# Performance work log

Measured on AMD Instinct MI355X. Metric: run time of the kernel, lower is better.

## Reference

```python
"""Hybrid bidirectional encoder layer: macaron SwiGLU pair around a gated parallel token-mixing sub-layer
(dilated sliding-window attention mixture + FNet Fourier mixing + memory cross-attention), sandwich RMSNorm,
shared T5 relative-position bias table.

Inputs: x_prompt (BATCH, SEQ, D_MODEL), x_sample (DEC_BATCH, DEC_SEQ, D_MODEL),
        mem_prompt (BATCH, MEM_TOKENS, D_MODEL), mem_sample (DEC_BATCH, MEM_TOKENS, D_MODEL), weights.
Outputs: (y_prompt (BATCH, SEQ, D_MODEL), y_sample (DEC_BATCH, DEC_SEQ, D_MODEL)).
"""
import math
import jax, jax.numpy as jnp
from jax import lax

D_MODEL = 2048
BATCH = 16
SEQ = 2048
DEPTH = 1
DEC_BATCH = 4
DEC_SEQ = 4096

DILATED_GROUPS = ((128, 1), (512, 4), (2048, 16))
N_DIL_GROUPS = 3
GROUP_HEADS = 4
ATTN_HEAD_DIM = 128
ATTN_HEADS = N_DIL_GROUPS * GROUP_HEADS
ATTN_WIDTH = ATTN_HEADS * ATTN_HEAD_DIM
ATTN_OUT = GROUP_HEADS * ATTN_HEAD_DIM
FNET_GROUPS = 4
FNET_GROUP_DIM = 256
FNET_WIDTH = FNET_GROUPS * FNET_GROUP_DIM
MEM_TOKENS = 256
MEM_HEADS = 4
MEM_HEAD_DIM = 256
MEM_WIDTH = MEM_HEADS * MEM_HEAD_DIM
IN_WIDTH = 3 * ATTN_WIDTH + FNET_WIDTH + MEM_WIDTH
N_BRANCHES = 3
D_FF = 5632
N_BUCKETS = 32
MAX_EXACT = 8
REL_MAX_DIST = 1024
RMS_EPS = 1e-6
NEG_INF = -1e30


def _rms(x, g):
    xf = x.astype(jnp.float32)
    y = xf * lax.rsqrt(jnp.mean(xf * xf, axis=-1, keepdims=True) + RMS_EPS)
    return (y * g.astype(jnp.float32)).astype(x.dtype)


def _swiglu(h, w_in, w_out):
    a, b = jnp.split(h @ w_in, 2, axis=-1)
    return (jax.nn.silu(a) * b) @ w_out


def _t5_bucket(rel):
    half = N_BUCKETS // 2
    n = jnp.abs(rel)
    nf = jnp.maximum(n, 1).astype(jnp.float32)
    large = MAX_EXACT + (jnp.log(nf / MAX_EXACT) / math.log(REL_MAX_DIST / MAX_EXACT)
                         * (half - MAX_EXACT)).astype(jnp.int32)
    large = jnp.minimum(large, half - 1)
    return jnp.where(rel > 0, half, 0) + jnp.where(n < MAX_EXACT, n, large)


def _dilated_group(q, k, v, window, dil, bias_table):
    B, S, H, E = q.shape
    L = S // dil
    R = window // (2 * dil)
    nblk = -(-L // R)
    Lp = nblk * R

    def sub(t):
        return t.reshape(B, L, dil, H, E).transpose(0, 2, 1, 3, 4)

    qs = jnp.pad(sub(q), ((0, 0), (0, 0), (0, Lp - L), (0, 0), (0, 0))).reshape(B, dil, nblk, R, H, E)

    def key_blocks(t):
        tp = jnp.pad(sub(t), ((0, 0), (0, 0), (R, Lp - L + R), (0, 0), (0, 0)))
        tp = tp.reshape(B, dil, nblk + 2, R, H, E)
        return jnp.concatenate([tp[:, :, :-2], tp[:, :, 1:-1], tp[:, :, 2:]], axis=3)

    kb = key_blocks(k)
    vb = key_blocks(v)
    s_idx = jnp.arange(R)[:, None]
    t_idx = jnp.arange(3 * R)[None, :]
    delta = t_idx - R - s_idx
    bias = bias_table[_t5_bucket(delta * dil)].transpose(2, 0, 1).astype(jnp.float32)
    key_sub = jnp.arange(nblk)[:, None, None] * R - R + t_idx[None]
    valid = (jnp.abs(delta) <= R)[None] & (key_sub >= 0) & (key_sub < L)

    logits = jnp.einsum('bdnqhe,bdnkhe->bdnhqk', qs, kb).astype(jnp.float32) * (E ** -0.5) + bias
    logits = jnp.where(valid[:, None], logits, NEG_INF)
    m = jnp.max(logits, axis=-1, keepdims=True)
    p = jnp.exp(logits - m)
    den = jnp.sum(p, axis=-1, keepdims=True)
    o = jnp.einsum('bdnhqk,bdnkhe->bdnqhe', p / den, vb.astype(jnp.float32))
    lse = (m + jnp.log(den))[..., 0]
    o = o.reshape(B, dil, Lp, H, E)[:, :, :L].transpose(0, 2, 1, 3, 4).reshape(B, S, H, E)
    lse = lse.transpose(0, 1, 2, 4, 3).reshape(B, dil, Lp, H)[:, :, :L].transpose(0, 2, 1, 3).reshape(B, S, H)
    return o, lse


def _dilated_mixture(q, k, v, rel_bias):
    B, S = q.shape[:2]
    outs, lses = [], []
    for g, (window, dil) in enumerate(DILATED_GROUPS):
        o, lse = _dilated_group(q[:, :, g], k[:, :, g], v[:, :, g], window, dil,
                                rel_bias[:, g * GROUP_HEADS:(g + 1) * GROUP_HEADS])
        outs.append(o)
        lses.append(lse)
    alpha = jax.nn.softmax(jnp.stack(lses, axis=0), axis=0)
    o = jnp.sum(alpha[..., None] * jnp.stack(outs, axis=0), axis=0)
    return o.reshape(B, S, ATTN_OUT).astype(q.dtype)


def _fourier(u):
    B, S, _ = u.shape
    ug = u.reshape(B, S, FNET_GROUPS, FNET_GROUP_DIM).astype(jnp.float32)
    f = jnp.fft.fft2(ug, axes=(1, 3), norm="ortho").real
    return f.reshape(B, S, FNET_WIDTH).astype(u.dtype)


def _memory(q_m, mem, mem_norm, w_mem_kv):
    B, S, _ = q_m.shape
    M = mem.shape[1]
    kv = (_rms(mem, mem_norm) @ w_mem_kv).reshape(B, M, 2, MEM_HEADS, MEM_HEAD_DIM)
    q = q_m.reshape(B, S, MEM_HEADS, MEM_HEAD_DIM)
    logits = jnp.einsum('bshe,bmhe->bhsm', q, kv[:, :, 0]).astype(jnp.float32) * (MEM_HEAD_DIM ** -0.5)
    p = jax.nn.softmax(logits, axis=-1)
    o = jnp.einsum('bhsm,bmhe->bshe', p, kv[:, :, 1].astype(jnp.float32))
    return o.reshape(B, S, MEM_WIDTH).astype(q_m.dtype)


def _layer(x, mem, rel_bias, f1_pre, f1_wi, f1_wo, f1_post, mix_pre, mem_norm, w_in, w_mem_kv,
           w_gate, b_gate, w_pa, w_pf, w_pm, w_out, mix_post, f2_pre, f2_wi, f2_wo, f2_post):
    B, S, D = x.shape
    x = x + 0.5 * _rms(_swiglu(_rms(x, f1_pre), f1_wi, f1_wo), f1_post)
    h = _rms(x, mix_pre)
    z = h @ w_in
    qkv_a = z[..., :3 * ATTN_WIDTH].reshape(B, S, 3, N_DIL_GROUPS, GROUP_HEADS, ATTN_HEAD_DIM)
    u_f = z[..., 3 * ATTN_WIDTH:3 * ATTN_WIDTH + FNET_WIDTH]
    q_m = z[..., 3 * ATTN_WIDTH + FNET_WIDTH:]
    a = _dilated_mixture(qkv_a[:, :, 0], qkv_a[:, :, 1], qkv_a[:, :, 2], rel_bias)
    f = _fourier(u_f)
    m = _memory(q_m, mem, mem_norm, w_mem_kv)
    gates = jax.nn.sigmoid((h @ w_gate + b_gate).astype(jnp.float32)).astype(x.dtype).reshape(B, S, N_BRANCHES, D)
    merged = gates[:, :, 0] * (a @ w_pa) + gates[:, :, 1] * (f @ w_pf) + gates[:, :, 2] * (m @ w_pm)
    x = x + _rms(merged @ w_out, mix_post)
    x = x + 0.5 * _rms(_swiglu(_rms(x, f2_pre), f2_wi, f2_wo), f2_post)
    return x


def setup_inputs(seed: int = 0) -> dict:
    key = jax.random.key(seed)
    ks = jax.random.split(key, 32)
    f32 = jnp.float32

    def w(k, shape, fan_in):
        return jax.random.normal(k, shape, f32) * (fan_in ** -0.5)

    def gain(k):
        return 1.0 + 0.01 * jax.random.normal(k, (DEPTH, D_MODEL), f32)

    return {
        "x_prompt": jax.random.normal(ks[0], (BATCH, SEQ, D_MODEL), f32),
        "x_sample": jax.random.normal(ks[1], (DEC_BATCH, DEC_SEQ, D_MODEL), f32),
        "mem_prompt": jax.random.normal(ks[2], (BATCH, MEM_TOKENS, D_MODEL), f32),
        "mem_sample": jax.random.normal(ks[3], (DEC_BATCH, MEM_TOKENS, D_MODEL), f32),
        "rel_bias": 0.1 * jax.random.normal(ks[4], (N_BUCKETS, ATTN_HEADS), f32),
        "ffn1_norm_pre": gain(ks[5]),
        "ffn1_w_in": w(ks[6], (DEPTH, D_MODEL, 2 * D_FF), D_MODEL),
        "ffn1_w_out": w(ks[7], (DEPTH, D_FF, D_MODEL), D_FF),
        "ffn1_norm_post": gain(ks[8]),
        "mix_norm_pre": gain(ks[9]),
        "mem_norm": gain(ks[10]),
        "w_in": w(ks[11], (DEPTH, D_MODEL, IN_WIDTH), D_MODEL),
        "w_mem_kv": w(ks[12], (DEPTH, D_MODEL, 2 * MEM_WIDTH), D_MODEL),
        "w_gate": w(ks[13], (DEPTH, D_MODEL, N_BRANCHES * D_MODEL), D_MODEL),
        "b_gate": 0.01 * jax.random.normal(ks[14], (DEPTH, N_BRANCHES * D_MODEL), f32),
        "w_proj_attn": w(ks[15], (DEPTH, ATTN_OUT, D_MODEL), ATTN_OUT),
        "w_proj_fnet": w(ks[16], (DEPTH, FNET_WIDTH, D_MODEL), FNET_WIDTH),
        "w_proj_mem": w(ks[17], (DEPTH, MEM_WIDTH, D_MODEL), MEM_WIDTH),
        "w_out": w(ks[18], (DEPTH, D_MODEL, D_MODEL), D_MODEL),
        "mix_norm_post": gain(ks[19]),
        "ffn2_norm_pre": gain(ks[20]),
        "ffn2_w_in": w(ks[21], (DEPTH, D_MODEL, 2 * D_FF), D_MODEL),
        "ffn2_w_out": w(ks[22], (DEPTH, D_FF, D_MODEL), D_FF),
        "ffn2_norm_post": gain(ks[23]),
    }


def reference(x_prompt, x_sample, mem_prompt, mem_sample, rel_bias,
              ffn1_norm_pre, ffn1_w_in, ffn1_w_out, ffn1_norm_post,
              mix_norm_pre, mem_norm, w_in, w_mem_kv, w_gate, b_gate,
              w_proj_attn, w_proj_fnet, w_proj_mem, w_out, mix_norm_post,
              ffn2_norm_pre, ffn2_w_in, ffn2_w_out, ffn2_norm_post):
    y_prompt = x_prompt
    y_sample = x_sample
    for l in range(DEPTH):
        lw = (ffn1_norm_pre[l], ffn1_w_in[l], ffn1_w_out[l], ffn1_norm_post[l],
              mix_norm_pre[l], mem_norm[l], w_in[l], w_mem_kv[l], w_gate[l], b_gate[l],
              w_proj_attn[l], w_proj_fnet[l], w_proj_mem[l], w_out[l], mix_norm_post[l],
              ffn2_norm_pre[l], ffn2_w_in[l], ffn2_w_out[l], ffn2_norm_post[l])
        y_prompt = _layer(y_prompt, mem_prompt, rel_bias, *lw)
        y_sample = _layer(y_sample, mem_sample, rel_bias, *lw)
    return (y_prompt, y_sample)
```

## Files before the change

### kernel.hip

```cpp
#include <hip/hip_runtime.h>
#include <hip/hip_cooperative_groups.h>
#include <cstdio>
#include <cstdint>
namespace cg = cooperative_groups;

#ifndef MK_COOP
#define MK_COOP 1
#endif

#define LAS __attribute__((address_space(3)))
typedef unsigned short bf16_t;
typedef short bf16x8 __attribute__((ext_vector_type(8)));
typedef float f32x4 __attribute__((ext_vector_type(4)));
typedef float f32x16 __attribute__((ext_vector_type(16)));
typedef unsigned u32x4 __attribute__((ext_vector_type(4)));
typedef unsigned u32x2 __attribute__((ext_vector_type(2)));

constexpr int TT = 49152, DM = 2048, DFF = 5632, NIN = 6656, NGT = 6144, CH = 16384, NAFM = 2560;
constexpr int TP = 32768;
constexpr float RMS_EPS = 1e-6f;
constexpr float LOG2E = 1.4426950408889634f;
constexpr size_t MiB = 1u << 20;
constexpr size_t WS_W1U = 1 * MiB;
constexpr size_t WS_W1D = WS_W1U + 44 * MiB;
constexpr size_t WS_W2U = WS_W1D + 22 * MiB;
constexpr size_t WS_W2D = WS_W2U + 44 * MiB;
constexpr size_t WS_WIN = WS_W2D + 22 * MiB;
constexpr size_t WS_WG = WS_WIN + 26 * MiB;
constexpr size_t WS_WKV = WS_WG + 24 * MiB;
constexpr size_t WS_WP = WS_WKV + 8 * MiB;
constexpr size_t WS_WO = WS_WP + 10 * MiB;
constexpr size_t WS_XN = WS_WO + 8 * MiB;
constexpr size_t WS_H = WS_XN + 192 * MiB;
constexpr size_t WS_ZG = WS_H;
constexpr size_t WS_AFM = WS_ZG + 208 * MiB;
constexpr size_t WS_YT = WS_AFM + 80 * MiB;
constexpr size_t WS_LSE = WS_YT + 64 * MiB;
constexpr size_t WS_DS2 = WS_LSE + 1 * MiB;
constexpr size_t WS_DS4 = WS_DS2 + 16 * MiB;
constexpr size_t WS_D256 = WS_DS4 + 64 * MiB;
constexpr size_t WS_MEMN = WS_D256 + 1 * MiB;
constexpr size_t WS_KV = WS_MEMN + 20 * MiB;
constexpr size_t WS_END = WS_H + 528 * MiB;
static_assert(WS_KV + 20 * MiB <= WS_END, "overlay map");

constexpr int LDS_BYTES = 139264;

__device__ __forceinline__ unsigned cvt_pk_bf16(float lo, float hi) { unsigned r; asm volatile("v_cvt_pk_bf16_f32 %0, %1, %2" : "=v"(r) : "v"(lo), "v"(hi)); return r; }
__device__ __forceinline__ float bf_lo(unsigned u) { return __uint_as_float(u << 16); }
__device__ __forceinline__ float bf_hi(unsigned u) { return __uint_as_float(u & 0xffff0000u); }
__device__ __forceinline__ float wave_sum(float v) {
#pragma unroll
    for (int o = 1; o < 64; o <<= 1) v += __shfl_xor(v, o);
    return v;
}
__device__ __forceinline__ float sigmoidf_(float x) { return __builtin_amdgcn_rcpf(1.0f + __builtin_amdgcn_exp2f(-x * LOG2E)); }

namespace pg8 {
constexpr int BM = 256, BK = 64, HALF = 128, HTB = HALF * BK * 2, STAGE_BYTES = 8 * HTB, NXCD = 8, WGM = 8;
__host__ __device__ __forceinline__ int lds_byte(int r, int c) { const int st = (r >> 4) * 2 + (c >> 5), rr = r & 15, cc = c & 31, ob = rr * 64 + cc * 2; return st * 1024 + (ob ^ (((ob >> 9) & 1) << 5)); }
__host__ __device__ __forceinline__ void stage_rc(int b, int& R, int& C) { const int st = b / 1024, sb = b % 1024, swz = sb ^ (((sb >> 9) & 1) << 5); R = (st >> 1) * 16 + swz / 64; C = (st & 1) * 32 + (swz % 64) / 2; }
__host__ __device__ __forceinline__ int perm32(int rho) { const int n = rho >> 4, i = rho & 15; return 8 * (i >> 2) + 4 * n + (i & 3); }

struct Unit { const char* A; const char* B; bf16_t* C; const bf16_t* C2; int nt; int aux; };
struct PN { int pm, pn; };
struct StaticOrder {
    int nM, nN, nwg, G, c;
    __device__ void init(int M, int N, int G_, int c_) { nM = M / BM; nN = N / BM; nwg = nM * nN; G = G_; c = c_; }
    __device__ bool next(int i, PN& u) const {
        const long L = (long)i * G + c; if (L >= nwg) return false;
        int wgid = (int)L; { const int q = nwg / NXCD, r = nwg % NXCD, xcd = wgid % NXCD, off = wgid / NXCD; wgid = (xcd < r ? xcd * (q + 1) : r * (q + 1) + (xcd - r) * q) + off; }
        const int nig = WGM * nN, gid = wgid / nig, fm = gid * WGM, gsz = (nM - fm) < WGM ? (nM - fm) : WGM;
        u.pm = fm + ((wgid % nig) % gsz); u.pn = (wgid % nig) / gsz; return true;
    }
};

template <int ACT> struct EpiStore {
    int ldc; const float* bias;
    __device__ __forceinline__ void operator()(const f32x4 (&acc)[2][2][4][2], const Unit& u, int wr, int wc, int fr, int fq) const {
        bf16_t* base = u.C + (size_t)(wr * 64 + fr) * ldc + wc * 32 + 8 * fq;
        f32x4 bv[2][2];
        if (ACT == 1) {
// ... 158 lines not shown
    __device__ __forceinline__ bool next(int i, pg8::Unit& u) const {
        const int L = i * G + c; if (L >= nunits) return false;
        const int lg = (S == 4096) ? 4 : 3; const int pn = L & ((1 << lg) - 1); int t = L >> lg; const int pm = t & 1; t >>= 1; const int g = t & 3; const int b = t >> 2;
        u.A = D + (size_t)pm * 256 * 256 * 2; u.B = Z + ((size_t)(b * S + pn * 256) * NIN + 4608 + g * 256) * 2;
        u.C = Yt + (size_t)(b * 1024 + g * 256) * (2 * S) + (size_t)pm * S + pn * 256; u.C2 = nullptr; u.nt = 4; u.aux = 0; return true; }
};
struct SchedF2 {
    const char* DS; const char* Yt; bf16_t* AFM; int S, nunits, G, c;
    __device__ __forceinline__ bool next(int i, pg8::Unit& u) const {
        const int L = i * G + c; if (L >= nunits) return false;
        const int lg = (S == 4096) ? 4 : 3; const int pn = L & 3; const int t = L >> 2; const int pm = t & ((1 << lg) - 1); const int b = t >> lg;
        u.A = DS + (size_t)pm * 256 * (2 * S) * 2; u.B = Yt + (size_t)(b * 1024 + pn * 256) * (2 * S) * 2;
        u.C = AFM + (size_t)(b * S + pm * 256) * NAFM + 512 + pn * 256; u.C2 = nullptr; u.nt = (2 * S) >> 6; u.aux = 0; return true; }
};
struct SchedP {
    pg8::StaticOrder so; const char* AFM; const char* WP; bf16_t* Gc;
    __device__ __forceinline__ bool next(int i, pg8::Unit& u) const {
        const int j = i / 3, b = i - 3 * j; pg8::PN p; if (!so.next(j, p)) return false;
        const int koff = (b == 0) ? 0 : (b == 1 ? 512 : 1536);
        u.A = AFM + ((size_t)p.pm * 256 * NAFM + koff) * 2; u.B = WP + ((size_t)p.pn * 256 * NAFM + koff) * 2;
        u.C = Gc + (size_t)p.pm * 256 * NGT + p.pn * 256; u.C2 = u.C + b * 2048; u.nt = (b == 0) ? 8 : 16; u.aux = b + 4 * (b * 2048 + p.pn * 256); return true; }
};

__device__ __forceinline__ void row_op(const bf16_t* y, const float* xin, float* xout, bf16_t* xn, const float* g_post, const float* g_pre, float cres, int lane) {
    float v[32];
#pragma unroll
    for (int j = 0; j < 4; ++j) { const int e0 = j * 512 + lane * 8; const f32x4 a = *(const f32x4*)(xin + e0), b = *(const f32x4*)(xin + e0 + 4);
#pragma unroll
        for (int e = 0; e < 4; ++e) { v[j * 8 + e] = a[e]; v[j * 8 + 4 + e] = b[e]; } }
    if (y) {
        float yv[32]; float ss = 0.f;
#pragma unroll
        for (int j = 0; j < 4; ++j) { const u32x4 w = *(const u32x4*)(y + j * 512 + lane * 8);
            yv[j * 8 + 0] = bf_lo(w.x); yv[j * 8 + 1] = bf_hi(w.x); yv[j * 8 + 2] = bf_lo(w.y); yv[j * 8 + 3] = bf_hi(w.y);
            yv[j * 8 + 4] = bf_lo(w.z); yv[j * 8 + 5] = bf_hi(w.z); yv[j * 8 + 6] = bf_lo(w.w); yv[j * 8 + 7] = bf_hi(w.w); }
#pragma unroll
        for (int i = 0; i < 32; ++i) ss += yv[i] * yv[i];
        ss = wave_sum(ss);
        const float rs = cres * (1.0f / sqrtf(ss * (1.0f / DM) + RMS_EPS));
#pragma unroll
        for (int j = 0; j < 4; ++j) { const int e0 = j * 512 + lane * 8; const f32x4 a = *(const f32x4*)(g_post + e0), b = *(const f32x4*)(g_post + e0 + 4);
#pragma unroll
            for (int e = 0; e < 4; ++e) { v[j * 8 + e] += yv[j * 8 + e] * rs * a[e]; v[j * 8 + 4 + e] += yv[j * 8 + 4 + e] * rs * b[e]; } }
    }
    if (xout) {
#pragma unroll
        for (int j = 0; j < 4; ++j) { const int e0 = j * 512 + lane * 8;
            *(f32x4*)(xout + e0) = (f32x4){v[j * 8 + 0], v[j * 8 + 1], v[j * 8 + 2], v[j * 8 + 3]};
            *(f32x4*)(xout + e0 + 4) = (f32x4){v[j * 8 + 4], v[j * 8 + 5], v[j * 8 + 6], v[j * 8 + 7]}; }
    }
    if (xn) {
        float ss = 0.f;
#pragma unroll
        for (int i = 0; i < 32; ++i) ss += v[i] * v[i];
        ss = wave_sum(ss);
        const float rs = 1.0f / sqrtf(ss * (1.0f / DM) + RMS_EPS);
#pragma unroll
        for (int j = 0; j < 4; ++j) { const int e0 = j * 512 + lane * 8; const f32x4 a = *(const f32x4*)(g_pre + e0), b = *(const f32x4*)(g_pre + e0 + 4);
            u32x4 w; w.x = cvt_pk_bf16(v[j * 8 + 0] * rs * a[0], v[j * 8 + 1] * rs * a[1]); w.y = cvt_pk_bf16(v[j * 8 + 2] * rs * a[2], v[j * 8 + 3] * rs * a[3]);
            w.z = cvt_pk_bf16(v[j * 8 + 4] * rs * b[0], v[j * 8 + 5] * rs * b[1]); w.w = cvt_pk_bf16(v[j * 8 + 6] * rs * b[2], v[j * 8 + 7] * rs * b[3]);
            *(u32x4*)(xn + e0) = w; }
    }
}

__device__ __forceinline__ void transpose_item(const float* W, int N, bf16_t* WT, int ldk, int koff, int row_off, int k0, int n0, LAS float* scr, int lane) {
#pragma unroll 8
    for (int i = 0; i < 32; ++i) { const int kk = 2 * i + (lane >> 5); scr[kk * 33 + (lane & 31)] = W[(size_t)(k0 + kk) * N + n0 + (lane & 31)]; }
    asm volatile("s_waitcnt lgkmcnt(0)" ::: "memory");
    const int c = lane & 7;
#pragma unroll
    for (int j = 0; j < 4; ++j) { const int n = (lane >> 3) + 8 * j; const LAS float* s = scr + (8 * c) * 33 + n;
        u32x4 o; o.x = cvt_pk_bf16(s[0 * 33], s[1 * 33]); o.y = cvt_pk_bf16(s[2 * 33], s[3 * 33]); o.z = cvt_pk_bf16(s[4 * 33], s[5 * 33]); o.w = cvt_pk_bf16(s[6 * 33], s[7 * 33]);
        *(u32x4*)(WT + (size_t)(row_off + n) * ldk + koff + k0 + 8 * c) = o; }
    asm volatile("s_waitcnt lgkmcnt(0)" ::: "memory");
}
__device__ __forceinline__ void convert_weight(const float* W, int K, int N, bf16_t* WT, int ldk, int koff, bool swiglu_perm, LAS float* scr, int gw, int ngw, int lane) {
    const int nblk = N / 32, nitems = (K / 64) * nblk;
    for (int it = gw; it < nitems; it += ngw) {
        const int kb = it / nblk, nb = it - kb * nblk, n0 = nb * 32;
        int row_off = n0;
        if (swiglu_perm) { const int half = (n0 >= DFF) ? 1 : 0; const int n1 = n0 - half * DFF; row_off = (n1 >> 7) * 256 + half * 128 + (n1 & 127); }
        transpose_item(W, N, WT, ldk, koff, row_off - 0, kb * 64, n0, scr, lane);
    }
}

__device__ __forceinline__ int crow(int r, int hi) { return (r & 3) + 8 * (r >> 2) + 4 * hi; }
__device__ __forceinline__ bf16x8 pack8(const f32x16& s, int b) {
    u32x4 w; w.x = cvt_pk_bf16(s[b + 0], s[b + 1]); w.y = cvt_pk_bf16(s[b + 2], s[b + 3]); w.z = cvt_pk_bf16(s[b + 4], s[b + 5]); w.w = cvt_pk_bf16(s[b + 6], s[b + 7]);
    return __builtin_bit_cast(bf16x8, w);
}
__device__ __forceinline__ void dil_attn_unit(bf16_t* z, float* lse, const LAS float* biasL, int S, int unit, int lane) {
    const int h12 = unit >> 9, w = unit & 511;
    const int g = h12 >> 2, sh = 2 * g, L = S >> sh;
    const int spb = S >> 5; const int b = w / spb, v = w - b * spb; const int nlb = L >> 5; const int r = v / nlb, lb = v - r * nlb; const int l0 = lb * 32;
    const int q = lane & 31, hi = lane >> 5; const int lq = l0 + q;
    const size_t seqbase = (size_t)b * S;
    bf16_t* qrow = z + (seqbase + ((size_t)lq << sh) + r) * NIN + h12 * 128;
    bf16x8 qf[8];
#pragma unroll
    for (int ks = 0; ks < 8; ++ks) qf[ks] = *(const bf16x8*)(qrow + ks * 16 + hi * 8);
    f32x16 o[4];
#pragma unroll
    for (int dt = 0; dt < 4; ++dt)
#pragma unroll
        for (int i = 0; i < 16; ++i) o[dt][i] = 0.f;
// ... 155 lines not shown
        if (nloc == 0u) { xcd_barrier_complete(bar, b.x, nloc, nx); b.st[0] = nloc; b.st[1] = nx; }
        const unsigned old = xb_add(&bar[XB_XSUB(b.x)], 1u);
        const unsigned gen = old / nloc;
        if (old + 1u == (gen + 1u) * nloc) {
            __builtin_amdgcn_fence(__ATOMIC_RELEASE, "agent");
            asm volatile("s_waitcnt vmcnt(0)" ::: "memory");
            const unsigned og = xb_add(&bar[XB_TOP], 1u);
            const unsigned tg = og / nx;
            if (og + 1u == (tg + 1u) * nx) xb_add(&bar[XB_TOPGEN], 1u);
            else XB_SPIN(xb_ld(&bar[XB_TOPGEN]) == tg, bar);
            __builtin_amdgcn_fence(__ATOMIC_ACQUIRE, "agent");
            xb_add(&bar[XB_XGEN(b.x)], 1u);
            asm volatile("s_waitcnt vmcnt(0)" ::: "memory");
        } else {
            XB_SPIN(xb_ld(&bar[XB_XGEN(b.x)]) == gen, bar);
            __builtin_amdgcn_fence(__ATOMIC_ACQUIRE, "agent");
            asm volatile("s_waitcnt vmcnt(0)" ::: "memory");
        }
    }
    __syncthreads();
}

struct Args { const float* in[24]; float* out; unsigned char* ws; int ph_lo, ph_hi, coop, pad; };
constexpr int N_PHASES = 28;

__global__ void __launch_bounds__(512, 2) mk_fwd(Args args) {
    extern __shared__ __attribute__((aligned(16))) unsigned char lds_raw[];
    LAS unsigned char* lds = (LAS unsigned char*)lds_raw;
    const int G = gridDim.x, bx = blockIdx.x;
    unsigned char* ws = args.ws;
    float* out = args.out;
    bf16_t* XN = (bf16_t*)(ws + WS_XN); bf16_t* Hb = (bf16_t*)(ws + WS_H);
    bf16_t* ZG = (bf16_t*)(ws + WS_ZG); bf16_t* AFM = (bf16_t*)(ws + WS_AFM); bf16_t* YT = (bf16_t*)(ws + WS_YT); float* LSE = (float*)(ws + WS_LSE);
    bf16_t* DS2 = (bf16_t*)(ws + WS_DS2); bf16_t* DS4 = (bf16_t*)(ws + WS_DS4); bf16_t* D256 = (bf16_t*)(ws + WS_D256);
    bf16_t* MEMN = (bf16_t*)(ws + WS_MEMN); bf16_t* KV = (bf16_t*)(ws + WS_KV);
#if MK_COOP
    cg::grid_group grid = cg::this_grid();
    volatile LAS unsigned* xst = (volatile LAS unsigned*)(lds + 131072 + 64);
    if (threadIdx.x < 2) xst[threadIdx.x] = 0u;
    __syncthreads();
    const XcdBarrier xbar = xcd_barrier_post((unsigned*)ws, xst);
#endif

#ifndef PROBE_DUP
#define PROBE_DUP 1000
#endif
    for (int pi = args.ph_lo; pi < args.ph_hi; ++pi) {
        const int ph = (pi <= PROBE_DUP) ? pi : pi - 1;
        int tid = threadIdx.x; asm volatile("" : "+v"(tid));
        const int lane = tid & 63, wave = __builtin_amdgcn_readfirstlane(tid >> 6);
        const int gw = bx * 8 + wave, ngw = G * 8;
        const bool mix = (ph >= 4 && ph < 25);
        const int chunk = mix ? (ph - 4) / 7 : 0, mk = mix ? (ph - 4) % 7 : -1;
        const int S = (chunk == 2) ? 4096 : 2048, nseq = (chunk == 2) ? 4 : 8;
        const size_t crow0 = (size_t)chunk * CH;

        if (ph == 0) {
            LAS float* scr = (LAS float*)(lds + wave * 16384);
            convert_weight(args.in[6], DM, 2 * DFF, (bf16_t*)(ws + WS_W1U), DM, 0, true, scr, gw, ngw, lane);
            convert_weight(args.in[7], DFF, DM, (bf16_t*)(ws + WS_W1D), DFF, 0, false, scr, gw, ngw, lane);
            convert_weight(args.in[21], DM, 2 * DFF, (bf16_t*)(ws + WS_W2U), DM, 0, true, scr, gw, ngw, lane);
            convert_weight(args.in[22], DFF, DM, (bf16_t*)(ws + WS_W2D), DFF, 0, false, scr, gw, ngw, lane);
            convert_weight(args.in[11], DM, NIN, (bf16_t*)(ws + WS_WIN), DM, 0, false, scr, gw, ngw, lane);
            convert_weight(args.in[13], DM, NGT, (bf16_t*)(ws + WS_WG), DM, 0, false, scr, gw, ngw, lane);
            convert_weight(args.in[12], DM, DM, (bf16_t*)(ws + WS_WKV), DM, 0, false, scr, gw, ngw, lane);
            convert_weight(args.in[15], 512, DM, (bf16_t*)(ws + WS_WP), NAFM, 0, false, scr, gw, ngw, lane);
            convert_weight(args.in[16], 1024, DM, (bf16_t*)(ws + WS_WP), NAFM, 512, false, scr, gw, ngw, lane);
            convert_weight(args.in[17], 1024, DM, (bf16_t*)(ws + WS_WP), NAFM, 1536, false, scr, gw, ngw, lane);
            convert_weight(args.in[18], DM, DM, (bf16_t*)(ws + WS_WO), DM, 0, false, scr, gw, ngw, lane);
            for (int row = gw; row < TT; row += ngw) {
                const float* xr = (row < TP) ? args.in[0] + (size_t)row * DM : args.in[1] + (size_t)(row - TP) * DM;
                row_op(nullptr, xr, nullptr, XN + (size_t)row * DM, nullptr, args.in[5], 0.f, lane);
            }
        }
#ifndef DIS_G1
        if (ph == 1 || ph == 25) {
            SchedStd Sd; Sd.so.init(TT, 2 * DFF, G, bx); Sd.A = (const char*)XN; Sd.B = (const char*)(ws + (ph == 1 ? WS_W1U : WS_W2U)); Sd.C = Hb;
            Sd.a_tile = (size_t)256 * DM * 2; Sd.b_tile = (size_t)256 * DM * 2; Sd.ldc = DFF; Sd.ccols = 128; Sd.nt = DM / 64;
            pg8::EpiSwiGLU E{DFF};
            pg8::gemm_phase<pg8::EpiSwiGLU, SchedStd>(lds, tid, DM, DM, Sd, E);
        }
#endif
#ifndef DIS_G2
        if (ph == 2 || ph == 26 || mk == 0 || mk == 5) {
            const int nrep = (ph == 4) ? 2 : 1;
            for (int rep = 0; rep < nrep; ++rep) {
                SchedStd Sd; int lda, ldb;
                if (ph == 2 || ph == 26) { Sd.so.init(TT, DM, G, bx); Sd.A = (const char*)Hb; Sd.B = (const char*)(ws + (ph == 2 ? WS_W1D : WS_W2D)); Sd.C = XN; lda = DFF; ldb = DFF; Sd.ldc = DM; Sd.nt = DFF / 64; }
                else if (mk == 0 && rep == 0) { Sd.so.init(CH, NIN, G, bx); Sd.A = (const char*)(XN + crow0 * DM); Sd.B = (const char*)(ws + WS_WIN); Sd.C = ZG; lda = DM; ldb = DM; Sd.ldc = NIN; Sd.nt = DM / 64; }
                else if (mk == 0) { Sd.so.init(5120, DM, G, bx); Sd.A = (const char*)MEMN; Sd.B = (const char*)(ws + WS_WKV); Sd.C = KV; lda = DM; ldb = DM; Sd.ldc = DM; Sd.nt = DM / 64; }
                else { Sd.so.init(CH, DM, G, bx); Sd.A = (const char*)ZG; Sd.B = (const char*)(ws + WS_WO); Sd.C = YT; lda = NGT; ldb = DM; Sd.ldc = DM; Sd.nt = DM / 64; }
                Sd.a_tile = (size_t)256 * lda * 2; Sd.b_tile = (size_t)256 * ldb * 2; Sd.ccols = 256;
                pg8::EpiStore<0> E{Sd.ldc, nullptr};
                pg8::gemm_phase<pg8::EpiStore<0>, SchedStd>(lds, tid, lda, ldb, Sd, E);
            }
        }
#endif
#ifndef DIS_R3
        if (ph == 3) {
            for (int row = gw; row < TT; row += ngw) {
                const float* xr = (row < TP) ? args.in[0] + (size_t)row * DM : args.in[1] + (size_t)(row - TP) * DM;
                row_op(XN + (size_t)row * DM, xr, out + (size_t)row * DM, XN + (size_t)row * DM, args.in[8], args.in[9], 0.5f, lane);
            }
            for (int row = gw; row < 5120; row += ngw) {
                const float* xr = (row < 4096) ? args.in[2] + (size_t)row * DM : args.in[3] + (size_t)(row - 4096) * DM;
                row_op(nullptr, xr, nullptr, MEMN + (size_t)row * DM, nullptr, args.in[10], 0.f, lane);
            }
            const int gt = bx * 512 + tid, ngt = G * 512;
            for (int which = 0; which < 2; ++which) {
                const int SS = which ? 4096 : 2048; bf16_t* DS = which ? DS4 : DS2; const float scl = which ? 0.015625f : 0.022097086912079608f; const float inv = 2.0f / (float)SS;
                const int per_row = (2 * SS) / 8, total = SS * per_row;
                for (int idx = gt; idx < total; idx += ngt) { const int j = idx / per_row, k8 = (idx - j * per_row) * 8; float vv[8];
#pragma unroll
                    for (int e = 0; e < 8; ++e) { const int k = k8 + e; const int kk = k & (SS - 1); const int mm = (j * kk) & (SS - 1); const float x = (float)mm * inv;
                        vv[e] = (k >= SS) ? -sinpif(x) * scl : cospif(x) * scl; }
                    u32x4 w; w.x = cvt_pk_bf16(vv[0], vv[1]); w.y = cvt_pk_bf16(vv[2], vv[3]); w.z = cvt_pk_bf16(vv[4], vv[5]); w.w = cvt_pk_bf16(vv[6], vv[7]);
                    *(u32x4*)(DS + (size_t)j * (2 * SS) + k8) = w; }
            }
            for (int idx = gt; idx < 512 * 256 / 8; idx += ngt) { const int mrow = idx / 32, c8 = (idx - mrow * 32) * 8; float vv[8];
#pragma unroll
                for (int e = 0; e < 8; ++e) { const int cc = c8 + e; const int mm = ((mrow & 255) * cc) & 255; const float x = (float)mm * (2.0f / 256.0f);
                    vv[e] = (mrow >= 256) ? sinpif(x) * 0.0625f : cospif(x) * 0.0625f; }
                u32x4 w; w.x = cvt_pk_bf16(vv[0], vv[1]); w.y = cvt_pk_bf16(vv[2], vv[3]); w.z = cvt_pk_bf16(vv[4], vv[5]); w.w = cvt_pk_bf16(vv[6], vv[7]);
                *(u32x4*)(D256 + (size_t)mrow * 256 + c8) = w; }
        }
#endif
#ifndef DIS_M1
        if (mk == 1) {
#ifndef DIS_F1
            { SchedF1 Sf{(const char*)D256, (const char*)ZG, YT, S, nseq * 4 * 2 * (S >> 8), G, bx};
              pg8::EpiStore<0> E{2 * S, nullptr};
              pg8::gemm_phase<pg8::EpiStore<0>, SchedF1>(lds, tid, 256, NIN, Sf, E); }
#endif
            LAS float* biasL = (LAS float*)lds;
#ifndef DIS_BIAS
            for (int idx = tid; idx < 12 * 129; idx += 512) { const int h12 = idx / 129, dd = idx - h12 * 129 - 64; const int g = h12 >> 2;
                biasL[h12 * 132 + dd + 64] = args.in[4][t5_bucket(dd * (1 << (2 * g))) * 12 + h12] * LOG2E; }
#endif
            __syncthreads();
#ifndef DIS_DIL
            for (int u = gw; u < 12 * 512; u += ngw) dil_attn_unit(ZG, LSE, biasL, S, u, lane);
// ... 4 lines not shown
#endif
            __syncthreads();
        }
#endif
#ifndef DIS_M2
        if (mk == 2) {
            { SchedF2 Sf{(const char*)(chunk == 2 ? DS4 : DS2), (const char*)YT, AFM, S, nseq * (S >> 8) * 4, G, bx};
              pg8::EpiStore<0> E{NAFM, nullptr};
              pg8::gemm_phase<pg8::EpiStore<0>, SchedF2>(lds, tid, 2 * S, 2 * S, Sf, E); }
            for (int t = gw; t < CH; t += ngw) { const int j = lane >> 4, e0 = (lane & 15) * 8;
                const float l0 = LSE[(size_t)t * 12 + j], l1 = LSE[(size_t)t * 12 + 4 + j], l2 = LSE[(size_t)t * 12 + 8 + j];
                const float mxl = fmaxf(l0, fmaxf(l1, l2)); float w0 = __builtin_amdgcn_exp2f(l0 - mxl), w1 = __builtin_amdgcn_exp2f(l1 - mxl), w2 = __builtin_amdgcn_exp2f(l2 - mxl);
                const float iw = 1.0f / (w0 + w1 + w2); w0 *= iw; w1 *= iw; w2 *= iw;
                const bf16_t* zr = ZG + (size_t)t * NIN + j * 128 + e0;
                const u32x4 a = *(const u32x4*)zr, b = *(const u32x4*)(zr + 512), c = *(const u32x4*)(zr + 1024);
                u32x4 o;
                o.x = cvt_pk_bf16(w0 * bf_lo(a.x) + w1 * bf_lo(b.x) + w2 * bf_lo(c.x), w0 * bf_hi(a.x) + w1 * bf_hi(b.x) + w2 * bf_hi(c.x));
                o.y = cvt_pk_bf16(w0 * bf_lo(a.y) + w1 * bf_lo(b.y) + w2 * bf_lo(c.y), w0 * bf_hi(a.y) + w1 * bf_hi(b.y) + w2 * bf_hi(c.y));
                o.z = cvt_pk_bf16(w0 * bf_lo(a.z) + w1 * bf_lo(b.z) + w2 * bf_lo(c.z), w0 * bf_hi(a.z) + w1 * bf_hi(b.z) + w2 * bf_hi(c.z));
                o.w = cvt_pk_bf16(w0 * bf_lo(a.w) + w1 * bf_lo(b.w) + w2 * bf_lo(c.w), w0 * bf_hi(a.w) + w1 * bf_hi(b.w) + w2 * bf_hi(c.w));
                *(u32x4*)(AFM + (size_t)t * NAFM + j * 128 + e0) = o; }
        }
#endif
#ifndef DIS_M3
        if (mk == 3) {
            SchedStd Sd; Sd.so.init(CH, NGT, G, bx); Sd.A = (const char*)(XN + crow0 * DM); Sd.B = (const char*)(ws + WS_WG); Sd.C = ZG;
            Sd.a_tile = (size_t)256 * DM * 2; Sd.b_tile = (size_t)256 * DM * 2; Sd.ldc = NGT; Sd.ccols = 256; Sd.nt = DM / 64;
            pg8::EpiStore<0> E{NGT, nullptr};
            pg8::gemm_phase<pg8::EpiStore<0>, SchedStd>(lds, tid, DM, DM, Sd, E);
        }
#endif
#ifndef DIS_M4
        if (mk == 4) {
            SchedP Sp; Sp.so.init(CH, DM, G, bx); Sp.AFM = (const char*)AFM; Sp.WP = (const char*)(ws + WS_WP); Sp.Gc = ZG;
            pg8::EpiGateRMW E{NGT, args.in[14]};
            pg8::gemm_phase<pg8::EpiGateRMW, SchedP>(lds, tid, NAFM, NAFM, Sp, E);
        }
#endif
#ifndef DIS_R6
        if (mk == 6 || ph == 27) {
            const int r0 = (ph == 27) ? 0 : (int)crow0, nr = (ph == 27) ? TT : CH;
            for (int row = gw; row < nr; row += ngw) { const size_t gr = (size_t)(r0 + row);
                const bf16_t* yr = (ph == 27) ? XN + gr * DM : YT + (size_t)row * DM;
                row_op(yr, out + gr * DM, out + gr * DM, (ph == 27) ? nullptr : XN + gr * DM, (ph == 27 ? args.in[23] : args.in[19]), args.in[20], ph == 27 ? 0.5f : 1.0f, lane); }
        }
#endif

#if MK_COOP
        if (pi + 1 < args.ph_hi) { if (pi == args.ph_lo) grid.sync(); else xcd_barrier(xbar); }
#endif
    }
}

extern "C" void kernel_launch(void* const* d_in, const int* in_sizes, int n_in, void* d_out, int out_size, void* d_ws, size_t ws_size, hipStream_t stream) {
    static int grid = 0;
    if (grid == 0) {
        if (n_in != 24 || out_size != TT * DM || ws_size < WS_END) { fprintf(stderr, "kernel_launch: unexpected shapes (n_in %d out %d ws %zu)\n", n_in, out_size, ws_size); grid = -1; return; }
        int dev = 0, cus = 0, per_cu = 0;
        hipGetDevice(&dev); hipDeviceGetAttribute(&cus, hipDeviceAttributeMultiprocessorCount, dev);
        if (hipFuncSetAttribute((const void*)mk_fwd, hipFuncAttributeMaxDynamicSharedMemorySize, LDS_BYTES) != hipSuccess) { fprintf(stderr, "kernel_launch: hipFuncSetAttribute failed\n"); grid = -1; return; }
        if (hipOccupancyMaxActiveBlocksPerMultiprocessor(&per_cu, (const void*)mk_fwd, 512, LDS_BYTES) != hipSuccess || per_cu < 1) { fprintf(stderr, "kernel_launch: occupancy query says %d\n", per_cu); per_cu = 1; }
        (void)hipGetLastError();
        grid = cus * 1;
    }
    if (grid < 0) return;
    Args a{};
    for (int i = 0; i < 24; ++i) a.in[i] = (const float*)d_in[i];
    a.out = (float*)d_out; a.ws = (unsigned char*)d_ws;
#if MK_COOP
    (void)hipMemsetAsync(d_ws, 0, 16384, stream);
    a.ph_lo = 0; a.ph_hi = N_PHASES + (PROBE_DUP < 1000 ? 1 : 0); a.coop = 1;
    void* kargs[] = {&a};
    hipError_t e = hipLaunchCooperativeKernel((const void*)mk_fwd, dim3(grid), dim3(512), kargs, LDS_BYTES, stream);
    if (e != hipSuccess) fprintf(stderr, "cooperative launch failed: %s (grid %d)\n", hipGetErrorString(e), grid);
#else
    for (int ph = 0; ph < N_PHASES; ++ph) {
        a.ph_lo = ph; a.ph_hi = ph + 1; a.coop = 0;
        hipLaunchKernelGGL(mk_fwd, dim3(grid), dim3(512), LDS_BYTES, stream, a);
    }
#endif
}
```

Measured before the change: 10.65 ms.

## Merge gate GEMM into input projection phase, reuse FFN weight buffers, store residual in bf16

After: 10.58 ms. Within noise of the previous version (-0.6%).

```diff
diff --git a/kernel.hip b/kernel.hip
--- a/kernel.hip
+++ b/kernel.hip
@@ -23,9 +23,8 @@
 constexpr size_t MiB = 1u << 20;
 constexpr size_t WS_W1U = 1 * MiB;
 constexpr size_t WS_W1D = WS_W1U + 44 * MiB;
-constexpr size_t WS_W2U = WS_W1D + 22 * MiB;
-constexpr size_t WS_W2D = WS_W2U + 44 * MiB;
-constexpr size_t WS_WIN = WS_W2D + 22 * MiB;
+constexpr size_t WS_YT = WS_W1D + 22 * MiB;
+constexpr size_t WS_WIN = WS_YT + 66 * MiB;
 constexpr size_t WS_WG = WS_WIN + 26 * MiB;
 constexpr size_t WS_WKV = WS_WG + 24 * MiB;
 constexpr size_t WS_WP = WS_WKV + 8 * MiB;
@@ -33,18 +32,20 @@
 constexpr size_t WS_XN = WS_WO + 8 * MiB;
 constexpr size_t WS_H = WS_XN + 192 * MiB;
 constexpr size_t WS_ZG = WS_H;
-constexpr size_t WS_AFM = WS_ZG + 208 * MiB;
-constexpr size_t WS_YT = WS_AFM + 80 * MiB;
-constexpr size_t WS_LSE = WS_YT + 64 * MiB;
-constexpr size_t WS_DS2 = WS_LSE + 1 * MiB;
+constexpr size_t WS_GG = WS_ZG + 208 * MiB;
+constexpr size_t WS_AFM = WS_GG + 192 * MiB;
+constexpr size_t WS_LSE = WS_AFM + 80 * MiB;
+constexpr size_t WS_MEMN = WS_LSE + 1 * MiB;
+constexpr size_t WS_KV = WS_MEMN + 20 * MiB;
+constexpr size_t WS_HEND = WS_H + 528 * MiB;
+static_assert(WS_KV + 20 * MiB <= WS_HEND, "overlay map");
+constexpr size_t WS_DS2 = WS_HEND;
 constexpr size_t WS_DS4 = WS_DS2 + 16 * MiB;
 constexpr size_t WS_D256 = WS_DS4 + 64 * MiB;
-constexpr size_t WS_MEMN = WS_D256 + 1 * MiB;
-constexpr size_t WS_KV = WS_MEMN + 20 * MiB;
-constexpr size_t WS_END = WS_H + 528 * MiB;
-static_assert(WS_KV + 20 * MiB <= WS_END, "overlay map");
-
-constexpr int LDS_BYTES = 139264;
+constexpr size_t WS_END = WS_D256 + 1 * MiB;
+static_assert(WS_END <= 1024 * MiB, "workspace");
+
+constexpr int LDS_BYTES = 140288;
 
 __device__ __forceinline__ unsigned cvt_pk_bf16(float lo, float hi) { unsigned r; asm volatile("v_cvt_pk_bf16_f32 %0, %1, %2" : "=v"(r) : "v"(lo), "v"(hi)); return r; }
 __device__ __forceinline__ float bf_lo(unsigned u) { return __uint_as_float(u << 16); }
@@ -57,7 +58,7 @@
 __device__ __forceinline__ float sigmoidf_(float x) { return __builtin_amdgcn_rcpf(1.0f + __builtin_amdgcn_exp2f(-x * LOG2E)); }
 
 namespace pg8 {
-constexpr int BM = 256, BK = 64, HALF = 128, HTB = HALF * BK * 2, STAGE_BYTES = 8 * HTB, NXCD = 8, WGM = 8;
+constexpr int BM = 256, BK = 64, HALF = 128, HTB = HALF * BK * 2, STAGE_BYTES = 8 * HTB, NXCD = 8, WGM = 4;
 __host__ __device__ __forceinline__ int lds_byte(int r, int c) { const int st = (r >> 4) * 2 + (c >> 5), rr = r & 15, cc = c & 31, ob = rr * 64 + cc * 2; return st * 1024 + (ob ^ (((ob >> 9) & 1) << 5)); }
 __host__ __device__ __forceinline__ void stage_rc(int b, int& R, int& C) { const int st = b / 1024, sb = b % 1024, swz = sb ^ (((sb >> 9) & 1) << 5); R = (st >> 1) * 16 + swz / 64; C = (st & 1) * 32 + (swz % 64) / 2; }
 __host__ __device__ __forceinline__ int perm32(int rho) { const int n = rho >> 4, i = rho & 15; return 8 * (i >> 2) + 4 * n + (i & 3); }
@@ -262,12 +263,20 @@
         u.C = Gc + (size_t)p.pm * 256 * NGT + p.pn * 256; u.C2 = u.C + b * 2048; u.nt = (b == 0) ? 8 : 16; u.aux = b + 4 * (b * 2048 + p.pn * 256); return true; }
 };
 
-__device__ __forceinline__ void row_op(const bf16_t* y, const float* xin, float* xout, bf16_t* xn, const float* g_post, const float* g_pre, float cres, int lane) {
+template <bool XIN_BF16, bool XOUT_BF16>
+__device__ __forceinline__ void row_op(const bf16_t* y, const void* xin_, void* xout_, bf16_t* xn, const float* g_post, const float* g_pre, float cres, int lane) {
     float v[32];
+    if (XIN_BF16) { const bf16_t* xin = (const bf16_t*)xin_;
+#pragma unroll
+        for (int j = 0; j < 4; ++j) { const u32x4 w = *(const u32x4*)(xin + j * 512 + lane * 8);
+            v[j * 8 + 0] = bf_lo(w.x); v[j * 8 + 1] = bf_hi(w.x); v[j * 8 + 2] = bf_lo(w.y); v[j * 8 + 3] = bf_hi(w.y);
+            v[j * 8 + 4] = bf_lo(w.z); v[j * 8 + 5] = bf_hi(w.z); v[j * 8 + 6] = bf_lo(w.w); v[j * 8 + 7] = bf_hi(w.w); }
+    } else { const float* xin = (const float*)xin_;
 #pragma unroll
     for (int j = 0; j < 4; ++j) { const int e0 = j * 512 + lane * 8; const f32x4 a = *(const f32x4*)(xin + e0), b = *(const f32x4*)(xin + e0 + 4);
 #pragma unroll
         for (int e = 0; e < 4; ++e) { v[j * 8 + e] = a[e]; v[j * 8 + 4 + e] = b[e]; } }
+    }
     if (y) {
         float yv[32]; float ss = 0.f;
 #pragma unroll
@@ -283,11 +292,17 @@
 #pragma unroll
             for (int e = 0; e < 4; ++e) { v[j * 8 + e] += yv[j * 8 + e] * rs * a[e]; v[j * 8 + 4 + e] += yv[j * 8 + 4 + e] * rs * b[e]; } }
     }
-    if (xout) {
+    if (xout_) {
+        if (XOUT_BF16) { bf16_t* xout = (bf16_t*)xout_;
+#pragma unroll
+            for (int j = 0; j < 4; ++j) { u32x4 w; w.x = cvt_pk_bf16(v[j * 8 + 0], v[j * 8 + 1]); w.y = cvt_pk_bf16(v[j * 8 + 2], v[j * 8 + 3]); w.z = cvt_pk_bf16(v[j * 8 + 4], v[j * 8 + 5]); w.w = cvt_pk_bf16(v[j * 8 + 6], v[j * 8 + 7]);
+                *(u32x4*)(xout + j * 512 + lane * 8) = w; }
+        } else { float* xout = (float*)xout_;
 #pragma unroll
         for (int j = 0; j < 4; ++j) { const int e0 = j * 512 + lane * 8;
             *(f32x4*)(xout + e0) = (f32x4){v[j * 8 + 0], v[j * 8 + 1], v[j * 8 + 2], v[j * 8 + 3]};
             *(f32x4*)(xout + e0 + 4) = (f32x4){v[j * 8 + 4], v[j * 8 + 5], v[j * 8 + 6], v[j * 8 + 7]}; }
+        }
     }
     if (xn) {
         float ss = 0.f;
@@ -304,23 +319,23 @@
 }
 
 __device__ __forceinline__ void transpose_item(const float* W, int N, bf16_t* WT, int ldk, int koff, int row_off, int k0, int n0, LAS float* scr, int lane) {
-#pragma unroll 8
-    for (int i = 0; i < 32; ++i) { const int kk = 2 * i + (lane >> 5); scr[kk * 33 + (lane & 31)] = W[(size_t)(k0 + kk) * N + n0 + (lane & 31)]; }
+#pragma unroll 16
+    for (int i = 0; i < 64; ++i) scr[i * 65 + lane] = W[(size_t)(k0 + i) * N + n0 + lane];
     asm volatile("s_waitcnt lgkmcnt(0)" ::: "memory");
     const int c = lane & 7;
 #pragma unroll
-    for (int j = 0; j < 4; ++j) { const int n = (lane >> 3) + 8 * j; const LAS float* s = scr + (8 * c) * 33 + n;
-        u32x4 o; o.x = cvt_pk_bf16(s[0 * 33], s[1 * 33]); o.y = cvt_pk_bf16(s[2 * 33], s[3 * 33]); o.z = cvt_pk_bf16(s[4 * 33], s[5 * 33]); o.w = cvt_pk_bf16(s[6 * 33], s[7 * 33]);
+    for (int j = 0; j < 8; ++j) { const int n = (lane >> 3) + 8 * j; const LAS float* s = scr + (8 * c) * 65 + n;
+        u32x4 o; o.x = cvt_pk_bf16(s[0 * 65], s[1 * 65]); o.y = cvt_pk_bf16(s[2 * 65], s[3 * 65]); o.z = cvt_pk_bf16(s[4 * 65], s[5 * 65]); o.w = cvt_pk_bf16(s[6 * 65], s[7 * 65]);
         *(u32x4*)(WT + (size_t)(row_off + n) * ldk + koff + k0 + 8 * c) = o; }
     asm volatile("s_waitcnt lgkmcnt(0)" ::: "memory");
 }
 __device__ __forceinline__ void convert_weight(const float* W, int K, int N, bf16_t* WT, int ldk, int koff, bool swiglu_perm, LAS float* scr, int gw, int ngw, int lane) {
-    const int nblk = N / 32, nitems = (K / 64) * nblk;
+    const int nblk = N / 64, nitems = (K / 64) * nblk;
     for (int it = gw; it < nitems; it += ngw) {
-        const int kb = it / nblk, nb = it - kb * nblk, n0 = nb * 32;
+        const int kb = it / nblk, nb = it - kb * nblk, n0 = nb * 64;
         int row_off = n0;
         if (swiglu_perm) { const int half = (n0 >= DFF) ? 1 : 0; const int n1 = n0 - half * DFF; row_off = (n1 >> 7) * 256 + half * 128 + (n1 & 127); }
-        transpose_item(W, N, WT, ldk, koff, row_off - 0, kb * 64, n0, scr, lane);
+        transpose_item(W, N, WT, ldk, koff, row_off, kb * 64, n0, scr, lane);
     }
 }
 
@@ -522,7 +537,7 @@
 }
 
 struct Args { const float* in[24]; float* out; unsigned char* ws; int ph_lo, ph_hi, coop, pad; };
-constexpr int N_PHASES = 28;
+constexpr int N_PHASES = 25;
 
 __global__ void __launch_bounds__(512, 2) mk_fwd(Args args) {
     extern __shared__ __attribute__((aligned(16))) unsigned char lds_raw[];
@@ -531,36 +546,34 @@
     unsigned char* ws = args.ws;
     float* out = args.out;
     bf16_t* XN = (bf16_t*)(ws + WS_XN); bf16_t* Hb = (bf16_t*)(ws + WS_H);
-    bf16_t* ZG = (bf16_t*)(ws + WS_ZG); bf16_t* AFM = (bf16_t*)(ws + WS_AFM); bf16_t* YT = (bf16_t*)(ws + WS_YT); float* LSE = (float*)(ws + WS_LSE);
+    bf16_t* ZG = (bf16_t*)(ws + WS_ZG); bf16_t* GG = (bf16_t*)(ws + WS_GG); bf16_t* AFM = (bf16_t*)(ws + WS_AFM); bf16_t* YT = (bf16_t*)(ws + WS_YT); float* LSE = (float*)(ws + WS_LSE);
     bf16_t* DS2 = (bf16_t*)(ws + WS_DS2); bf16_t* DS4 = (bf16_t*)(ws + WS_DS4); bf16_t* D256 = (bf16_t*)(ws + WS_D256);
     bf16_t* MEMN = (bf16_t*)(ws + WS_MEMN); bf16_t* KV = (bf16_t*)(ws + WS_KV);
 #if MK_COOP
     cg::grid_group grid = cg::this_grid();
-    volatile LAS unsigned* xst = (volatile LAS unsigned*)(lds + 131072 + 64);
+    volatile LAS unsigned* xst = (volatile LAS unsigned*)(lds + 139264 + 64);
     if (threadIdx.x < 2) xst[threadIdx.x] = 0u;
     __syncthreads();
     const XcdBarrier xbar = xcd_barrier_post((unsigned*)ws, xst);
 #endif
 
-#ifndef PROBE_DUP
-#define PROBE_DUP 1000
+#ifndef PROBE_MASK
+#define PROBE_MASK 0u
 #endif
     for (int pi = args.ph_lo; pi < args.ph_hi; ++pi) {
-        const int ph = (pi <= PROBE_DUP) ? pi : pi - 1;
+        int ph = 0; { int acc_ = 0; for (int p_ = 0; p_ < N_PHASES; ++p_) { const int w_ = 1 + (int)((PROBE_MASK >> p_) & 1u); if (pi >= acc_ && pi < acc_ + w_) ph = p_; acc_ += w_; } }
         int tid = threadIdx.x; asm volatile("" : "+v"(tid));
         const int lane = tid & 63, wave = __builtin_amdgcn_readfirstlane(tid >> 6);
         const int gw = bx * 8 + wave, ngw = G * 8;
-        const bool mix = (ph >= 4 && ph < 25);
-        const int chunk = mix ? (ph - 4) / 7 : 0, mk = mix ? (ph - 4) % 7 : -1;
+        const bool mix = (ph >= 4 && ph < 22);
+        const int chunk = mix ? (ph - 4) / 6 : 0, mk = mix ? (ph - 4) % 6 : -1;
         const int S = (chunk == 2) ? 4096 : 2048, nseq = (chunk == 2) ? 4 : 8;
         const size_t crow0 = (size_t)chunk * CH;
 
         if (ph == 0) {
-            LAS float* scr = (LAS float*)(lds + wave * 16384);
+            LAS float* scr = (LAS float*)(lds + wave * 17408);
             convert_weight(args.in[6], DM, 2 * DFF, (bf16_t*)(ws + WS_W1U), DM, 0, true, scr, gw, ngw, lane);
             convert_weight(args.in[7], DFF, DM, (bf16_t*)(ws + WS_W1D), DFF, 0, false, scr, gw, ngw, lane);
-            convert_weight(args.in[21], DM, 2 * DFF, (bf16_t*)(ws + WS_W2U), DM, 0, true, scr, gw, ngw, lane);
-            convert_weight(args.in[22], DFF, DM, (bf16_t*)(ws + WS_W2D), DFF, 0, false, scr, gw, ngw, lane);
             convert_weight(args.in[11], DM, NIN, (bf16_t*)(ws + WS_WIN), DM, 0, false, scr, gw, ngw, lane);
             convert_weight(args.in[13], DM, NGT, (bf16_t*)(ws + WS_WG), DM, 0, false, scr, gw, ngw, lane);
             convert_weight(args.in[12], DM, DM, (bf16_t*)(ws + WS_WKV), DM, 0, false, scr, gw, ngw, lane);
@@ -570,26 +583,27 @@
             convert_weight(args.in[18], DM, DM, (bf16_t*)(ws + WS_WO), DM, 0, false, scr, gw, ngw, lane);
             for (int row = gw; row < TT; row += ngw) {
                 const float* xr = (row < TP) ? args.in[0] + (size_t)row * DM : args.in[1] + (size_t)(row - TP) * DM;
-                row_op(nullptr, xr, nullptr, XN + (size_t)row * DM, nullptr, args.in[5], 0.f, lane);
+                row_op<false, false>(nullptr, xr, nullptr, XN + (size_t)row * DM, nullptr, args.in[5], 0.f, lane);
             }
         }
 #ifndef DIS_G1
-        if (ph == 1 || ph == 25) {
-            SchedStd Sd; Sd.so.init(TT, 2 * DFF, G, bx); Sd.A = (const char*)XN; Sd.B = (const char*)(ws + (ph == 1 ? WS_W1U : WS_W2U)); Sd.C = Hb;
+        if (ph == 1 || ph == 22) {
+            SchedStd Sd; Sd.so.init(TT, 2 * DFF, G, bx); Sd.A = (const char*)XN; Sd.B = (const char*)(ws + WS_W1U); Sd.C = Hb;
             Sd.a_tile = (size_t)256 * DM * 2; Sd.b_tile = (size_t)256 * DM * 2; Sd.ldc = DFF; Sd.ccols = 128; Sd.nt = DM / 64;
             pg8::EpiSwiGLU E{DFF};
             pg8::gemm_phase<pg8::EpiSwiGLU, SchedStd>(lds, tid, DM, DM, Sd, E);
         }
 #endif
 #ifndef DIS_G2
-        if (ph == 2 || ph == 26 || mk == 0 || mk == 5) {
-            const int nrep = (ph == 4) ? 2 : 1;
+        if (ph == 2 || ph == 23 || mk == 0 || mk == 4) {
+            const int nrep = (mk == 0) ? (bx >= 128 ? 3 : 2) : 1;
             for (int rep = 0; rep < nrep; ++rep) {
                 SchedStd Sd; int lda, ldb;
-                if (ph == 2 || ph == 26) { Sd.so.init(TT, DM, G, bx); Sd.A = (const char*)Hb; Sd.B = (const char*)(ws + (ph == 2 ? WS_W1D : WS_W2D)); Sd.C = XN; lda = DFF; ldb = DFF; Sd.ldc = DM; Sd.nt = DFF / 64; }
+                if (ph == 2 || ph == 23) { Sd.so.init(TT, DM, G, bx); Sd.A = (const char*)Hb; Sd.B = (const char*)(ws + WS_W1D); Sd.C = XN; lda = DFF; ldb = DFF; Sd.ldc = DM; Sd.nt = DFF / 64; }
                 else if (mk == 0 && rep == 0) { Sd.so.init(CH, NIN, G, bx); Sd.A = (const char*)(XN + crow0 * DM); Sd.B = (const char*)(ws + WS_WIN); Sd.C = ZG; lda = DM; ldb = DM; Sd.ldc = NIN; Sd.nt = DM / 64; }
-                else if (mk == 0) { Sd.so.init(5120, DM, G, bx); Sd.A = (const char*)MEMN; Sd.B = (const char*)(ws + WS_WKV); Sd.C = KV; lda = DM; ldb = DM; Sd.ldc = DM; Sd.nt = DM / 64; }
-                else { Sd.so.init(CH, DM, G, bx); Sd.A = (const char*)ZG; Sd.B = (const char*)(ws + WS_WO); Sd.C = YT; lda = NGT; ldb = DM; Sd.ldc = DM; Sd.nt = DM / 64; }
+                else if (mk == 0 && rep == 1) { Sd.so.init(CH, NGT, G, bx); Sd.A = (const char*)(XN + crow0 * DM); Sd.B = (const char*)(ws + WS_WG); Sd.C = GG; lda = DM; ldb = DM; Sd.ldc = NGT; Sd.nt = DM / 64; }
+                else if (mk == 0) { const int mrow0 = (chunk == 2 ? 16 : chunk * 8) * 256; Sd.so.init(nseq * 256, DM, G - 128, bx - 128); Sd.A = (const char*)(MEMN + (size_t)mrow0 * DM); Sd.B = (const char*)(ws + WS_WKV); Sd.C = KV + (size_t)mrow0 * DM; lda = DM; ldb = DM; Sd.ldc = DM; Sd.nt = DM / 64; }
+                else { Sd.so.init(CH, DM, G, bx); Sd.A = (const char*)GG; Sd.B = (const char*)(ws + WS_WO); Sd.C = YT; lda = NGT; ldb = DM; Sd.ldc = DM; Sd.nt = DM / 64; }
                 Sd.a_tile = (size_t)256 * lda * 2; Sd.b_tile = (size_t)256 * ldb * 2; Sd.ccols = 256;
                 pg8::EpiStore<0> E{Sd.ldc, nullptr};
                 pg8::gemm_phase<pg8::EpiStore<0>, SchedStd>(lds, tid, lda, ldb, Sd, E);
@@ -600,23 +614,30 @@
         if (ph == 3) {
             for (int row = gw; row < TT; row += ngw) {
                 const float* xr = (row < TP) ? args.in[0] + (size_t)row * DM : args.in[1] + (size_t)(row - TP) * DM;
-                row_op(XN + (size_t)row * DM, xr, out + (size_t)row * DM, XN + (size_t)row * DM, args.in[8], args.in[9], 0.5f, lane);
+                row_op<false, true>(XN + (size_t)row * DM, xr, out + (size_t)row * DM, XN + (size_t)row * DM, args.in[8], args.in[9], 0.5f, lane);
             }
             for (int row = gw; row < 5120; row += ngw) {
                 const float* xr = (row < 4096) ? args.in[2] + (size_t)row * DM : args.in[3] + (size_t)(row - 4096) * DM;
-                row_op(nullptr, xr, nullptr, MEMN + (size_t)row * DM, nullptr, args.in[10], 0.f, lane);
+                row_op<false, false>(nullptr, xr, nullptr, MEMN + (size_t)row * DM, nullptr, args.in[10], 0.f, lane);
             }
+            { LAS float* scr = (LAS float*)(lds + wave * 17408);
+              convert_weight(args.in[21], DM, 2 * DFF, (bf16_t*)(ws + WS_W1U), DM, 0, true, scr, gw, ngw, lane);
+              convert_weight(args.in[22], DFF, DM, (bf16_t*)(ws + WS_W1D), DFF, 0, false, scr, gw, ngw, lane); }
             const int gt = bx * 512 + tid, ngt = G * 512;
+            LAS float* ctab = (LAS float*)lds;
             for (int which = 0; which < 2; ++which) {
                 const int SS = which ? 4096 : 2048; bf16_t* DS = which ? DS4 : DS2; const float scl = which ? 0.015625f : 0.022097086912079608f; const float inv = 2.0f / (float)SS;
+                __syncthreads();
+                for (int m_ = tid; m_ < SS; m_ += 512) ctab[m_] = cospif((float)m_ * inv) * scl;
+                __syncthreads();
                 const int per_row = (2 * SS) / 8, total = SS * per_row;
                 for (int idx = gt; idx < total; idx += ngt) { const int j = idx / per_row, k8 = (idx - j * per_row) * 8; float vv[8];
 #pragma unroll
-                    for (int e = 0; e < 8; ++e) { const int k = k8 + e; const int kk = k & (SS - 1); const int mm = (j * kk) & (SS - 1); const float x = (float)mm * inv;
-                        vv[e] = (k >= SS) ? -sinpif(x) * scl : cospif(x) * scl; }
+                    for (int e = 0; e < 8; ++e) { const int k = k8 + e; const int kk = k & (SS - 1); const int mm = (j * kk + ((k >= SS) ? (SS >> 2) : 0)) & (SS - 1); vv[e] = ctab[mm]; }
                     u32x4 w; w.x = cvt_pk_bf16(vv[0], vv[1]); w.y = cvt_pk_bf16(vv[2], vv[3]); w.z = cvt_pk_bf16(vv[4], vv[5]); w.w = cvt_pk_bf16(vv[6], vv[7]);
                     *(u32x4*)(DS + (size_t)j * (2 * SS) + k8) = w; }
             }
+            __syncthreads();
             for (int idx = gt; idx < 512 * 256 / 8; idx += ngt) { const int mrow = idx / 32, c8 = (idx - mrow * 32) * 8; float vv[8];
 #pragma unroll
                 for (int e = 0; e < 8; ++e) { const int cc = c8 + e; const int mm = ((mrow & 255) * cc) & 255; const float x = (float)mm * (2.0f / 256.0f);
@@ -667,27 +688,20 @@
                 *(u32x4*)(AFM + (size_t)t * NAFM + j * 128 + e0) = o; }
         }
 #endif
-#ifndef DIS_M3
+#ifndef DIS_M4
         if (mk == 3) {
-            SchedStd Sd; Sd.so.init(CH, NGT, G, bx); Sd.A = (const char*)(XN + crow0 * DM); Sd.B = (const char*)(ws + WS_WG); Sd.C = ZG;
-            Sd.a_tile = (size_t)256 * DM * 2; Sd.b_tile = (size_t)256 * DM * 2; Sd.ldc = NGT; Sd.ccols = 256; Sd.nt = DM / 64;
-            pg8::EpiStore<0> E{NGT, nullptr};
-            pg8::gemm_phase<pg8::EpiStore<0>, SchedStd>(lds, tid, DM, DM, Sd, E);
-        }
-#endif
-#ifndef DIS_M4
-        if (mk == 4) {
-            SchedP Sp; Sp.so.init(CH, DM, G, bx); Sp.AFM = (const char*)AFM; Sp.WP = (const char*)(ws + WS_WP); Sp.Gc = ZG;
+            SchedP Sp; Sp.so.init(CH, DM, G, bx); Sp.AFM = (const char*)AFM; Sp.WP = (const char*)(ws + WS_WP); Sp.Gc = GG;
             pg8::EpiGateRMW E{NGT, args.in[14]};
             pg8::gemm_phase<pg8::EpiGateRMW, SchedP>(lds, tid, NAFM, NAFM, Sp, E);
         }
 #endif
 #ifndef DIS_R6
-        if (mk == 6 || ph == 27) {
-            const int r0 = (ph == 27) ? 0 : (int)crow0, nr = (ph == 27) ? TT : CH;
+        if (mk == 5 || ph == 24) {
+            const int r0 = (ph == 24) ? 0 : (int)crow0, nr = (ph == 24) ? TT : CH;
             for (int row = gw; row < nr; row += ngw) { const size_t gr = (size_t)(r0 + row);
-                const bf16_t* yr = (ph == 27) ? XN + gr * DM : YT + (size_t)row * DM;
-                row_op(yr, out + gr * DM, out + gr * DM, (ph == 27) ? nullptr : XN + gr * DM, (ph == 27 ? args.in[23] : args.in[19]), args.in[20], ph == 27 ? 0.5f : 1.0f, lane); }
+                const bf16_t* yr = (ph == 24) ? XN + gr * DM : YT + (size_t)row * DM;
+                if (ph == 24) row_op<true, false>(yr, out + gr * DM, out + gr * DM, nullptr, args.in[23], args.in[20], 0.5f, lane);
+                else row_op<true, true>(yr, out + gr * DM, out + gr * DM, XN + gr * DM, args.in[19], args.in[20], 1.0f, lane); }
         }
 #endif
 
@@ -714,7 +728,7 @@
     a.out = (float*)d_out; a.ws = (unsigned char*)d_ws;
 #if MK_COOP
     (void)hipMemsetAsync(d_ws, 0, 16384, stream);
-    a.ph_lo = 0; a.ph_hi = N_PHASES + (PROBE_DUP < 1000 ? 1 : 0); a.coop = 1;
+    a.ph_lo = 0; a.ph_hi = N_PHASES + __builtin_popcount(PROBE_MASK); a.coop = 1;
     void* kargs[] = {&a};
     hipError_t e = hipLaunchCooperativeKernel((const void*)mk_fwd, dim3(grid), dim3(512), kargs, LDS_BYTES, stream);
     if (e != hipSuccess) fprintf(stderr, "cooperative launch failed: %s (grid %d)\n", hipGetErrorString(e), grid);
```
